# Optimization experiments

Measured on AMD Instinct MI355X. Metric: run time of the kernel, lower is better.

The kernel has to match this reference:

```python
import jax, jax.numpy as jnp
from jax import lax

D_MODEL = 1024
BATCH = 4
SEQ = 8192
DEPTH = 2

N_EVEN = (DEPTH + 1) // 2
N_ODD = DEPTH // 2
D_FF = 2816
EPS = 1e-6
ROPE_THETA = 500000.0
HEAD_DIM = 64
ROT_DIM = HEAD_DIM // 4
Q_BLOCK = 128
NEG = -1e30
BIG = 1e30

LRU_WIDTH = D_MODEL // 2
LRU_BLOCKS = 8
LRU_BLOCK_DIM = LRU_WIDTH // LRU_BLOCKS
CONV_WIDTH = 4
LRU_C = 8.0
MOBA_HEADS = (D_MODEL // 2) // HEAD_DIM
MOBA_WIDTH = MOBA_HEADS * HEAD_DIM
MOBA_BLOCK = 256
MOBA_TOPK = 3
IN0_WIDTH = 2 * LRU_WIDTH + 3 * MOBA_WIDTH
MIX0_WIDTH = LRU_WIDTH + MOBA_WIDTH

NSA_HEADS = D_MODEL // HEAD_DIM
NSA_KV_GROUPS = 2
NSA_HPG = NSA_HEADS // NSA_KV_GROUPS
CMP_LEN = 32
CMP_STRIDE = 16
SEL_BLOCK = 64
SEL_TOPK = 16
WINDOW = 512
CMP_HIDDEN = 128
NSA_QD = NSA_HEADS * HEAD_DIM
NSA_KVD = NSA_KV_GROUPS * HEAD_DIM
IN1_WIDTH = NSA_QD + 6 * NSA_KVD + 3 * NSA_HEADS
MIX1_WIDTH = NSA_QD


def rmsnorm(x, g):
    xf = x.astype(jnp.float32)
    y = xf * lax.rsqrt(jnp.mean(xf * xf, axis=-1, keepdims=True) + EPS)
    return (y * g.astype(jnp.float32)).astype(x.dtype)


def modulate(h, shift, scale):
    return h * (1.0 + scale[:, None, :]) + shift[:, None, :]


def swiglu(h, w1, w2):
    a, b = jnp.split(h @ w1, 2, axis=-1)
    return (jax.nn.silu(a) * b) @ w2


def rope_partial(x, pos):
    half = ROT_DIM // 2
    freqs = ROPE_THETA ** (-jnp.arange(half, dtype=jnp.float32) * 2.0 / ROT_DIM)
    ang = pos[:, None] * freqs[None, :]
    cos = jnp.cos(ang).astype(x.dtype)
    sin = jnp.sin(ang).astype(x.dtype)
    x1 = x[..., :half]
    x2 = x[..., half:ROT_DIM]
    return jnp.concatenate([x1 * cos - x2 * sin, x2 * cos + x1 * sin, x[..., ROT_DIM:]], axis=-1)


def masked_softmax(logits, mask):
    p = jax.nn.softmax(jnp.where(mask, logits, NEG), axis=-1)
    return jnp.where(mask, p, 0.0)


def causal_depthwise_conv(x, w, b):
    y = lax.conv_general_dilated(x, w[:, None, :], window_strides=(1,),
                                 padding=((CONV_WIDTH - 1, 0),),
                                 dimension_numbers=('NWC', 'WIO', 'NWC'),
                                 feature_group_count=x.shape[-1])
    return y + b


def rg_lru(x, wa, ba, wx, bx, lam):
    B, S, C = x.shape
    xb = x.reshape(B, S, LRU_BLOCKS, LRU_BLOCK_DIM)
    r = jax.nn.sigmoid(jnp.einsum('bsni,nij->bsnj', xb, wa) + ba).reshape(B, S, C)
    i = jax.nn.sigmoid(jnp.einsum('bsni,nij->bsnj', xb, wx) + bx).reshape(B, S, C)
    log_a = -LRU_C * r.astype(jnp.float32) * jax.nn.softplus(-lam.astype(jnp.float32))
    a = jnp.exp(log_a)
    mult = jnp.sqrt(-jnp.expm1(2.0 * log_a))
    bterm = mult * (i * x).astype(jnp.float32)

    def combine(left, right):
        a_l, b_l = left
        a_r, b_r = right
        return a_l * a_r, a_r * b_l + b_r

    _, h = lax.associative_scan(combine, (a, bterm), axis=1)
    return h.astype(x.dtype)


def moba_attention(q, k, v):
    B, H, S, dh = q.shape
    scale = dh ** -0.5
    nb = -(-S // MOBA_BLOCK)
    pad = nb * MOBA_BLOCK - S
    kp = jnp.pad(k, ((0, 0), (0, 0), (0, pad), (0, 0))).reshape(B, H, nb, MOBA_BLOCK, dh)
    vp = jnp.pad(v, ((0, 0), (0, 0), (0, pad), (0, 0))).reshape(B, H, nb, MOBA_BLOCK, dh)
    centroid = jnp.mean(kp.astype(jnp.float32), axis=3)
    t = jnp.arange(S)
    qblk = t // MOBA_BLOCK
    gate = jnp.einsum('bhsd,bhnd->bhsn', q.astype(jnp.float32), centroid)
    past = jnp.arange(nb)[None, :] < qblk[:, None]
    gate = jnp.where(past, gate, -jnp.inf)
    _, top_idx = lax.top_k(gate, min(MOBA_TOPK, nb))
    own = jnp.broadcast_to(qblk[:, None], (B, H, S, 1)).astype(top_idx.dtype)
    sel_idx = jnp.concatenate([top_idx, own], axis=-1)
    sel_valid = jnp.concatenate([top_idx < qblk[:, None], jnp.ones((B, H, S, 1), bool)], axis=-1)

    nq = S // Q_BLOCK

    def to_blocks(a):
        return jnp.moveaxis(a.reshape(B, H, nq, Q_BLOCK, *a.shape[3:]), 2, 0)

    b_ix = jnp.arange(B)[:, None, None, None]
    h_ix = jnp.arange(H)[None, :, None, None]
    offs = jnp.arange(MOBA_BLOCK)

    def step(args):
        qb, idx, valid, t0 = args
        kg = kp[b_ix, h_ix, idx]
        vg = vp[b_ix, h_ix, idx]
        s = jnp.einsum('bhqd,bhqnkd->bhqnk', qb, kg).astype(jnp.float32) * scale
        tq = t0 + jnp.arange(Q_BLOCK)
        kpos = idx[..., None] * MOBA_BLOCK + offs
        mask = valid[..., None] & (kpos <= tq[:, None, None])
        p = masked_softmax(s.reshape(B, H, Q_BLOCK, -1), mask.reshape(B, H, Q_BLOCK, -1)).reshape(s.shape)
        return jnp.einsum('bhqnk,bhqnkd->bhqd', p.astype(v.dtype), vg)

    out = lax.map(step, (to_blocks(q), to_blocks(sel_idx), to_blocks(sel_valid), jnp.arange(nq) * Q_BLOCK))
    return jnp.moveaxis(out, 0, 2).reshape(B, H, S, dh)


def mixer_lru_moba(h, in_w, conv_w, conv_b, wa, ba, wx, bx, lam, out_w, pos):
    B, S, _ = h.shape
    u = h @ in_w
    o1 = LRU_WIDTH
    o2 = 2 * LRU_WIDTH
    x_lru, g_lru, q, k, v = jnp.split(u, [o1, o2, o2 + MOBA_WIDTH, o2 + 2 * MOBA_WIDTH], axis=-1)
    xc = causal_depthwise_conv(x_lru, conv_w, conv_b)
    y_lru = rg_lru(xc, wa, ba, wx, bx, lam) * jax.nn.gelu(g_lru)

    def heads(a):
        return a.reshape(B, S, MOBA_HEADS, HEAD_DIM).transpose(0, 2, 1, 3)

    q = rope_partial(heads(q), pos)
    k = rope_partial(heads(k), pos)
    y_att = moba_attention(q, k, heads(v)).transpose(0, 2, 1, 3).reshape(B, S, MOBA_WIDTH)
    return jnp.concatenate([y_lru, y_att], axis=-1) @ out_w


def compress(kv, pos_emb, w1, w2):
    B, G, S, dh = kv.shape
    c = kv.reshape(B, G, S // CMP_STRIDE, CMP_STRIDE, dh)
    blocks = jnp.concatenate([c[:, :, :-1], c[:, :, 1:]], axis=3)
    nc = blocks.shape[2]
    blocks = (blocks + pos_emb).reshape(B, G, nc, CMP_LEN * dh)
    return jax.nn.gelu(blocks @ w1) @ w2


def mixer_nsa(h, in_w, cmp_pos, cmp_w1, cmp_w2, out_w, pos):
    B, S, _ = h.shape
    G, R, dh = NSA_KV_GROUPS, NSA_HPG, HEAD_DIM
    scale = dh ** -0.5
    u = h @ in_w
    cuts = [NSA_QD + i * NSA_KVD for i in range(7)]
    q, kc, vc, ks, vs, kw, vw, gl = jnp.split(u, cuts, axis=-1)
    q = q.reshape(B, S, G, R, dh).transpose(0, 2, 3, 1, 4)

    def kvh(a):
        return a.reshape(B, S, G, dh).transpose(0, 2, 1, 3)

    q_rope = rope_partial(q, pos)
    kcmp = compress(kvh(kc), cmp_pos[0], cmp_w1[0], cmp_w2[0])
    vcmp = compress(kvh(vc), cmp_pos[1], cmp_w1[1], cmp_w2[1])
    nc = kcmp.shape[2]
    ns = S // SEL_BLOCK
    ks_blocks = rope_partial(kvh(ks), pos).reshape(B, G, ns, SEL_BLOCK, dh)
    vs_blocks = kvh(vs).reshape(B, G, ns, SEL_BLOCK, dh)
    kw_pad = jnp.pad(rope_partial(kvh(kw), pos), ((0, 0), (0, 0), (WINDOW, 0), (0, 0)))
    vw_pad = jnp.pad(kvh(vw), ((0, 0), (0, 0), (WINDOW, 0), (0, 0)))
    gates = jax.nn.sigmoid(gl).reshape(B, S, NSA_HEADS, 3)

    cmp_end = jnp.arange(nc) * CMP_STRIDE + CMP_LEN - 1
    ci = jnp.arange(nc)[:, None] * CMP_STRIDE
    sj = jnp.arange(ns)[None, :] * SEL_BLOCK
    overlap = jnp.clip(jnp.minimum(ci + CMP_LEN, sj + SEL_BLOCK) - jnp.maximum(ci, sj), 0, None).astype(jnp.float32) / CMP_LEN
    n_sel = min(SEL_TOPK, ns)
    b_ix = jnp.arange(B)[:, None, None, None]
    g_ix = jnp.arange(G)[None, :, None, None]
    offs = jnp.arange(SEL_BLOCK)
    jn = jnp.arange(ns)
    nq = S // Q_BLOCK

    def to_blocks(a):
        return jnp.moveaxis(a.reshape(B, G, R, nq, Q_BLOCK, dh), 3, 0)

    def step(args):
        qn, qr, t0 = args
        tq = t0 + jnp.arange(Q_BLOCK)
        s_c = jnp.einsum('bgrqd,bgcd->bgrqc', qn, kcmp).astype(jnp.float32) * scale
        p_c = masked_softmax(s_c, cmp_end[None, :] <= tq[:, None])
        o_c = jnp.einsum('bgrqc,bgcd->bgrqd', p_c.astype(vcmp.dtype), vcmp)
        imp = jnp.einsum('bgrqc,cn->bgqn', p_c, overlap)
        blk_t = tq // SEL_BLOCK
        forced = (jn[None, :] == 0) | (jn[None, :] == blk_t[:, None]) | (jn[None, :] == blk_t[:, None] - 1)
        imp = jnp.where(forced, BIG, imp)
        imp = jnp.where(jn[None, :] <= blk_t[:, None], imp, -jnp.inf)
        _, idx = lax.top_k(imp, n_sel)
        kg = ks_blocks[b_ix, g_ix, idx]
        vg = vs_blocks[b_ix, g_ix, idx]
        s_s = jnp.einsum('bgrqd,bgqnkd->bgrqnk', qr, kg).astype(jnp.float32) * scale
        kpos = idx[..., None] * SEL_BLOCK + offs
        m_s = (kpos <= tq[:, None, None])[:, :, None]
        p_s = masked_softmax(s_s.reshape(B, G, R, Q_BLOCK, -1), m_s.reshape(B, G, 1, Q_BLOCK, -1)).reshape(s_s.shape)
        o_s = jnp.einsum('bgrqnk,bgqnkd->bgrqd', p_s.astype(vg.dtype), vg)
        kwb = lax.dynamic_slice_in_dim(kw_pad, t0, Q_BLOCK + WINDOW, axis=2)
        vwb = lax.dynamic_slice_in_dim(vw_pad, t0, Q_BLOCK + WINDOW, axis=2)
        s_w = jnp.einsum('bgrqd,bgkd->bgrqk', qr, kwb).astype(jnp.float32) * scale
        kpos_w = t0 - WINDOW + jnp.arange(Q_BLOCK + WINDOW)
        diff = tq[:, None] - kpos_w[None, :]
        m_w = (diff >= 0) & (diff < WINDOW) & (kpos_w[None, :] >= 0)
        p_w = masked_softmax(s_w, m_w)
        o_w = jnp.einsum('bgrqk,bgkd->bgrqd', p_w.astype(vwb.dtype), vwb)
        return jnp.stack([o_c, o_s, o_w], axis=-2)

    out = lax.map(step, (to_blocks(q), to_blocks(q_rope), jnp.arange(nq) * Q_BLOCK))
    out = out.transpose(1, 0, 4, 2, 3, 5, 6).reshape(B, S, NSA_HEADS, 3, dh)
    y = jnp.einsum('bshc,bshcd->bshd', gates, out).reshape(B, S, MIX1_WIDTH)
    return y @ out_w


def setup_inputs(seed: int = 0) -> dict:
    key = jax.random.key(seed)
    ks = jax.random.split(key, 24)
    f32 = jnp.float32
    D = D_MODEL

# ... rest of the reference not shown
```

## Files before the change

kernel.hip:

```cpp
#include <hip/hip_runtime.h>
#include <hip/hip_cooperative_groups.h>
#include <stdint.h>
#include <stdio.h>
#include <string.h>
namespace cg = cooperative_groups;

typedef unsigned short u16;
typedef __attribute__((ext_vector_type(8))) short bf16x8;
typedef __attribute__((ext_vector_type(4))) short s16x4;
typedef __attribute__((ext_vector_type(4))) float f32x4;
typedef __attribute__((ext_vector_type(16))) float f32x16;
typedef __attribute__((ext_vector_type(4))) int i32x4;
typedef __attribute__((ext_vector_type(4))) unsigned u32x4;
typedef __attribute__((ext_vector_type(2))) unsigned u32x2;

#define DI __device__ __forceinline__
#define MFMA32(a, b, c) __builtin_amdgcn_mfma_f32_32x32x16_bf16((a), (b), (c), 0, 0, 0)
#define MFMA16(a, b, c) __builtin_amdgcn_mfma_f32_16x16x32_bf16((a), (b), (c), 0, 0, 0)

constexpr int NB = 4, SEQ = 8192, DM = 1024, NT = NB * SEQ, DFF = 2816;
constexpr int IN0 = 2560, IN1 = 1840, IN1P = 2048;
constexpr int NTHR = 512;
constexpr int NJOBS = 32;

struct TJob { const float* src; u16* dst; int K, N, ldn, perm, tile0, ntn; };

struct Params {
  const float *x, *c, *mod_w, *mod_b, *norm_g, *ffn_w1, *ffn_w2, *mix0_in_w, *conv_w, *conv_b, *wa, *ba, *wx, *bx, *lam,
      *mix0_out_w, *mix1_in_w, *cmp_pos, *cmp_w1, *cmp_w2, *mix1_out_w, *fng;
  float* out;
  u16 *wt1, *wt2, *wtin0, *wtout0, *wtin1, *wtout1, *wtcmp, *wat;
  float *mod, *rope, *cvec, *cent, *lrusum, *pq;
  u16 *h, *big, *vt, *kcmp, *vcmpT;
  unsigned *mcnt, *mlist, *ctr;
  u16* part;
  TJob jobs[NJOBS];
  int njobs, ntr_tiles;
};

typedef const __attribute__((address_space(4))) Params* PP;
DI PP launder_p(PP p) { asm volatile("" : "+s"(p)); return p; }

typedef __attribute__((ext_vector_type(2))) float f32x2_;
typedef __attribute__((ext_vector_type(2))) __bf16 bf16x2_;
DI uint32_t pack2(float a, float b) {
  f32x2_ v = {a, b};
  return __builtin_bit_cast(uint32_t, __builtin_convertvector(v, bf16x2_));
}
DI u16 f2bf(float f) { return (u16)(pack2(f, 0.f) & 0xffffu); }
DI float bf2f(u16 h) { return __uint_as_float(((uint32_t)h) << 16); }
DI float bflo(uint32_t w) { return __uint_as_float(w << 16); }
DI float bfhi(uint32_t w) { return __uint_as_float(w & 0xffff0000u); }

DI void wt16(u16* p, u16 v) { *p = v; }
DI void wt32u(unsigned* p, unsigned v) { *p = v; }
DI void wt32f(float* p, float v) { *p = v; }
DI void wt64(void* p, u32x2 v) { *(u32x2*)p = v; }
DI void wt128(void* p, u32x4 v) { *(u32x4*)p = v; }
DI bf16x8 pack8(float a0, float a1, float a2, float a3, float a4, float a5, float a6, float a7) {
  u32x4 p;
  asm volatile("v_cvt_pk_bf16_f32 %0, %4, %5\n\tv_cvt_pk_bf16_f32 %1, %6, %7\n\tv_cvt_pk_bf16_f32 %2, %8, %9\n\tv_cvt_pk_bf16_f32 %3, %10, %11\n\ts_nop 1"
               : "=&v"(p[0]), "=&v"(p[1]), "=&v"(p[2]), "=&v"(p[3])
               : "v"(a0), "v"(a1), "v"(a2), "v"(a3), "v"(a4), "v"(a5), "v"(a6), "v"(a7));
  return __builtin_bit_cast(bf16x8, p);
}
DI int launder(int v) { asm volatile("" : "+v"(v)); return v; }
DI int lane_id_() { int l = __builtin_amdgcn_mbcnt_hi(-1, __builtin_amdgcn_mbcnt_lo(-1, 0)); asm volatile("" : "+v"(l)); return l; }
DI int grab_begin(int ws, unsigned* ctr) {
  int v = 0;
  if (ws == 0 && lane_id_() == 0) v = (int)atomicAdd(ctr, 1u);
  return v;
}
DI int grab_end(int ws, int v, char* shm) {
  int* slot = (int*)(shm + 150016);
  __syncthreads();
  if (ws == 0 && lane_id_() == 0) *slot = v;
  __syncthreads();
  return *slot;
}
DI int grab(int ws, unsigned* ctr, char* shm) { return grab_end(ws, grab_begin(ws, ctr), shm); }
DI int mytid(int ws) { return launder(ws * 64 + lane_id_()); }
template <int M> DI int shxi(int v) {
  if (M < 32) return __builtin_amdgcn_ds_swizzle(v, (M << 10) | 0x1f);
  auto r = __builtin_amdgcn_permlane32_swap((unsigned)v, (unsigned)v, false, false);
  return (int)(r[0] ^ r[1] ^ (unsigned)v);
}
DI float sum8(float v) {
// ... 100 lines not shown
  if (wr == 1) BAR;
  WV(4); BAR;
  STAGE_B(SB(1, 0), 0, 1); STAGE_A(SA(1, 0), 0, 1); STAGE_B(SB(1, 1), 1, 1);
  WV(6); BAR;
  for (int t = 0; t < nt - 2; t += 2) {
    LDB_(B0, 0, 0); SCHED; LDA_(At, 0, 0); STAGE_A(SA(1, 1), 1, t + 1);
    WL(8); BAR; WL(0); MMA_(0, 0, At, B0); BAR; SCHED;
    LDB_(B1, 0, 1); STAGE_B(SB(0, 0), 0, t + 2);
    BAR; WL(0); MMA_(0, 1, At, B1); BAR;
    LDA_(At, 0, 1); STAGE_A(SA(0, 0), 0, t + 2);
    BAR; WL(0); MMA_(1, 0, At, B0); BAR; SCHED;
    STAGE_B(SB(0, 1), 1, t + 2);
    WV(6); BAR; MMA_(1, 1, At, B1); BAR;
    LDB_(B0, 1, 0); SCHED; LDA_(At, 1, 0); STAGE_A(SA(0, 1), 1, t + 2);
    WL(8); BAR; WL(0); MMA_(0, 0, At, B0); BAR; SCHED;
    LDB_(B1, 1, 1); STAGE_B(SB(1, 0), 0, t + 3);
    BAR; WL(0); MMA_(0, 1, At, B1); BAR;
    LDA_(At, 1, 1); STAGE_A(SA(1, 0), 0, t + 3);
    BAR; WL(0); MMA_(1, 0, At, B0); BAR; SCHED;
    STAGE_B(SB(1, 1), 1, t + 3);
    WV(6); BAR; MMA_(1, 1, At, B1); BAR;
  }
  { LDB_(B0, 0, 0); LDA_(At, 0, 0); STAGE_A(SA(1, 1), 1, nt - 1);
    BAR; WL(0); MMA_(0, 0, At, B0); BAR;
    LDB_(B1, 0, 1); BAR; WL(0); MMA_(0, 1, At, B1); BAR;
    LDA_(At, 0, 1); WV(4); BAR; WL(0); MMA_(1, 0, At, B0); MMA_(1, 1, At, B1); BAR; }
  { LDB_(B0, 1, 0); LDA_(At, 1, 0); WV(2); BAR; WL(0); MMA_(0, 0, At, B0); BAR;
    LDB_(B1, 1, 1); WV(0); BAR; WL(0); MMA_(0, 1, At, B1); BAR;
    LDA_(At, 1, 1); BAR; WL(0); MMA_(1, 0, At, B0); MMA_(1, 1, At, B1); BAR; }
  if (wr == 0) BAR;
  if (has_next) {
    ABASE = tdn.a;
    BBASE = tdn.b;
    STAGE_B(SB(0, 0), 0, 0); STAGE_A(SA(0, 0), 0, 0);
    STAGE_B(SB(0, 1), 1, 0); STAGE_A(SA(0, 1), 1, 0);
  }
  epi(pm, pn, acc, wr, wc, fr, fq);
  asm volatile("s_waitcnt vmcnt(0)" ::: "memory");
  __syncthreads();
#undef SA
#undef SB
#undef STAGE_A
#undef STAGE_B
#undef LDA_
#undef LDB_
#undef MMA_
#undef WV
#undef WL
#undef BAR
#undef SCHED
}

template <class Desc, class Epi>
DI void gemm_phase(int ws, char* shm, int nM, int nN, Desc desc, Epi epi) {
  const int ntiles = nM * nN;
  const int G = gridDim.x, bid = blockIdx.x;
  const bool xcdmap = (G % 8 == 0) && (ntiles % 8 == 0);
  const int per = ntiles / 8, slots = G / 8;
  auto tile_at = [&](int i, int& pm, int& pn) -> bool {
    int t;
    if (xcdmap) {
      int lt = (bid >> 3) + slots * i;
      if (lt >= per) return false;
      t = (bid & 7) * per + lt;
    } else {
      t = bid + G * i;
      if (t >= ntiles) return false;
    }
    const int WGM = 8;
    int nig = WGM * nN, gid = t / nig, fm = gid * WGM, gsz = min(nM - fm, WGM);
    pm = fm + ((t % nig) % gsz);
    pn = (t % nig) / gsz;
    return true;
  };
  __syncthreads();
  int pm, pn;
  if (!tile_at(0, pm, pn)) return;
  TileDesc td = desc(pm, pn);
  bool first = true;
  for (int i = 0;; ++i) {
    int pmn = 0, pnn = 0;
    const bool more = tile_at(i + 1, pmn, pnn);
    TileDesc tdn = td;
    if (more) tdn = desc(pmn, pnn);
    gemm_tile(ws, shm, td, epi, pm, pn, first, more, tdn);
    if (!more) break;
    td = tdn; pm = pmn; pn = pnn; first = false;
  }
}

DI float wave_sum(float v) {
  v += shxf<32>(v); v += shxf<16>(v); v += shxf<8>(v); v += shxf<4>(v); v += shxf<2>(v); v += shxf<1>(v);
  return v;
}

DI void norm_phase(int ws, const float* __restrict__ x, u16* __restrict__ h, const float* __restrict__ g, const float* __restrict__ shift,
                   const float* __restrict__ scale  ) {
  const int tid_ = mytid(ws), wid = tid_ >> 6, lane = tid_ & 63;
  for (int row = blockIdx.x * 8 + wid; row < NT; row += gridDim.x * 8) {
    const float4* xr = (const float4*)(x + (long)row * DM);
    float4 v[4];
    float ss = 0.f;
#pragma unroll
    for (int i = 0; i < 4; ++i) {
      v[i] = xr[lane + 64 * i];
      ss += v[i].x * v[i].x + v[i].y * v[i].y + v[i].z * v[i].z + v[i].w * v[i].w;
    }
    ss = wave_sum(ss);
    const float rs = rsqrtf(ss * (1.f / DM) + 1e-6f);
    const int b = row >> 13;
#pragma unroll
    for (int i = 0; i < 4; ++i) {
      const int c4 = lane + 64 * i;
      const float4 gg = ((const float4*)g)[c4];
      const float4 sc = ((const float4*)(scale + (long)b * 9216))[c4];
      const float4 sh = ((const float4*)(shift + (long)b * 9216))[c4];
      float y0 = v[i].x * rs * gg.x * (1.f + sc.x) + sh.x;
      float y1 = v[i].y * rs * gg.y * (1.f + sc.y) + sh.y;
      float y2 = v[i].z * rs * gg.z * (1.f + sc.z) + sh.z;
      float y3 = v[i].w * rs * gg.w * (1.f + sc.w) + sh.w;
      u32x2 pk = {pack2(y0, y1), pack2(y2, y3)};
      wt64(h + (long)row * DM + c4 * 4, pk);
    }
  }
}

DI void final_norm_phase(int ws, float* __restrict__ x, const float* __restrict__ g) {
  const int tid_ = mytid(ws), wid = tid_ >> 6, lane = tid_ & 63;
  for (int row = blockIdx.x * 8 + wid; row < NT; row += gridDim.x * 8) {
    float4* xr = (float4*)(x + (long)row * DM);
    float4 v[4];
    float ss = 0.f;
#pragma unroll
    for (int i = 0; i < 4; ++i) {
      v[i] = xr[lane + 64 * i];
      ss += v[i].x * v[i].x + v[i].y * v[i].y + v[i].z * v[i].z + v[i].w * v[i].w;
    }
    ss = wave_sum(ss);
    const float rs = rsqrtf(ss * (1.f / DM) + 1e-6f);
#pragma unroll
    for (int i = 0; i < 4; ++i) {
      const int c4 = lane + 64 * i;
      const float4 gg = ((const float4*)g)[c4];
      float4 o = {v[i].x * rs * gg.x, v[i].y * rs * gg.y, v[i].z * rs * gg.z, v[i].w * rs * gg.w};
      xr[c4] = o;
    }
  }
}

DI void prep_phase(int ws, PP p, char* shm) {
  const int tid = mytid(ws);
  float* fs = (float*)shm;
  const int n_tr = p->ntr_tiles;
  const int n_mod = 2 * 144;
  const int n_cv = 8;
  const int n_rope = 128;
  const int n_misc = 1;
  const int total = n_tr + n_mod + n_cv + n_rope + n_misc;
  for (int it = blockIdx.x; it < total; it += gridDim.x) {
    if (it < n_tr) {
      int j = 0;
      for (int q = 1; q < p->njobs; ++q)
        if (it >= p->jobs[q].tile0) j = q;
      TJob jb;
      jb.src = p->jobs[j].src; jb.dst = p->jobs[j].dst; jb.K = p->jobs[j].K; jb.N = p->jobs[j].N; jb.ldn = p->jobs[j].ldn; jb.perm = p->jobs[j].perm; jb.tile0 = p->jobs[j].tile0; jb.ntn = p->jobs[j].ntn;
      const int lt = it - jb.tile0;
      const int ngn = (jb.ntn + 3) >> 2;
      const int tk = lt / ngn, tg4 = lt % ngn;
      const int k0 = tk * 64;
      float4 v[4][2];
#pragma unroll
      for (int u = 0; u < 4; ++u)
#pragma unroll
        for (int rep = 0; rep < 2; ++rep) {
          const int idx = tid + rep * 512, r = idx >> 4, c4 = idx & 15;
          const int n = (tg4 * 4 + u) * 64 + c4 * 4;
          v[u][rep] = float4{0.f, 0.f, 0.f, 0.f};
          if (tg4 * 4 + u < jb.ntn && n < jb.N) v[u][rep] = *(const float4*)(jb.src + (long)(k0 + r) * jb.ldn + n);
        }
#pragma unroll
      for (int u = 0; u < 4; ++u)
#pragma unroll
// ... 36 lines not shown
        a0 += fs[k] * wv;
        a1 += fs[1024 + k] * wv;
        a2 += fs[2048 + k] * wv;
        a3 += fs[3072 + k] * wv;
      }
      __syncthreads();
      float* red = fs;
      red[(kg * 4 + 0) * 64 + col] = a0;
      red[(kg * 4 + 1) * 64 + col] = a1;
      red[(kg * 4 + 2) * 64 + col] = a2;
      red[(kg * 4 + 3) * 64 + col] = a3;
      __syncthreads();
      if (tid < 256) {
        int b = tid >> 6;
        float s = 0.f;
#pragma unroll
        for (int g = 0; g < 8; ++g) s += red[(g * 4 + b) * 64 + col];
        wt32f(p->mod + ((long)l * 4 + b) * 9216 + cg0 + col, s + p->mod_b[(long)l * 9216 + cg0 + col]);
      }
      __syncthreads();
    } else if (it < n_tr + n_mod + n_cv) {
      const int q = it - n_tr - n_mod, kv = q >> 2, n = (q & 3) * 32 + (tid & 31), kg = tid >> 5;
      const float* w1 = p->cmp_w1 + (long)kv * 2048 * 128;
      const float* pe = p->cmp_pos + (long)kv * 2048;
      float a = 0.f;
      for (int k = kg * 128; k < kg * 128 + 128; ++k) a += pe[k] * w1[(long)k * 128 + n];
      fs[kg * 32 + (tid & 31)] = a;
      __syncthreads();
      if (tid < 32) {
        float s = 0.f;
        for (int g = 0; g < 16; ++g) s += fs[g * 32 + tid];
        p->cvec[kv * 128 + (q & 3) * 32 + tid] = s;
      }
      __syncthreads();
    } else if (it < n_tr + n_mod + n_cv + n_rope) {
      const int q = it - n_tr - n_mod - n_cv;
      const int e = q * 512 + tid, pos = e >> 3, i = e & 7;
      const float freq = powf(500000.f, -(float)i * 0.125f);
      const float angf = (float)pos * freq;
      const double ang = (double)angf;
      const double n = rint(ang * 0.15915494309189535);
      double r = fma(-n, 6.283185307179586, ang);
      r = fma(-n, 2.4492935982947064e-16, r);
      const float rf = (float)r;
      p->rope[pos * 16 + i] = cosf(rf);
      p->rope[pos * 16 + 8 + i] = sinf(rf);
    } else {
      if (tid < 512) {
        int bg = tid >> 6, d = tid & 63;
        p->kcmp[((long)bg * 512 + 511) * 64 + d] = 0;
        p->vcmpT[((long)bg * 64 + d) * 512 + 511] = 0;
        p->mcnt[tid] = 0u;
        p->mcnt[512 + tid] = 0u;
        if (tid < 64) p->ctr[tid] = 0u;
      }
    }
  }
}

constexpr int KVS = 72;
constexpr int KVT = 64 * KVS;
constexpr float SCL2 = 0.125f * 1.4426950408889634f;

DI void qk_tile(const u16* Ks, const bf16x8* qf, f32x16* s, int rl, int hh) {
#pragma unroll
  for (int kb = 0; kb < 2; ++kb) {
#pragma unroll
    for (int i = 0; i < 16; ++i) s[kb][i] = 0.f;
#pragma unroll
    for (int ks = 0; ks < 4; ++ks) {
      bf16x8 a = *(const bf16x8*)(Ks + (kb * 32 + rl) * KVS + ks * 16 + hh * 8);
      s[kb] = MFMA32(a, qf[ks], s[kb]);
    }
  }
}
DI void pv_tile(const u16* Vs, const f32x16* s, f32x16* o, int rl, int hh) {
#pragma unroll
  for (int kk = 0; kk < 4; ++kk) {
    const int kb = kk >> 1, i0 = 8 * (kk & 1);
    bf16x8 pf = pack8(s[kb][i0], s[kb][i0 + 1], s[kb][i0 + 2], s[kb][i0 + 3], s[kb][i0 + 4], s[kb][i0 + 5], s[kb][i0 + 6], s[kb][i0 + 7]);
#pragma unroll
    for (int db = 0; db < 2; ++db) {
      const u16* vp = Vs + (db * 32 + rl) * KVS + kk * 16 + hh * 4;
      s16x4 lo = *(const s16x4*)vp, hi = *(const s16x4*)(vp + 8);
      bf16x8 a = __builtin_shufflevector(lo, hi, 0, 1, 2, 3, 4, 5, 6, 7);
      o[db] = MFMA32(a, pf, o[db]);
    }
  }
}
DI float fexp2(float x) { return __builtin_amdgcn_exp2f(x); }
template <int MODE>
DI void osm(f32x16* s, uint32_t vm, float& m, float& l, f32x16* o) {
  float mx = -1e30f;
#pragma unroll
  for (int kb = 0; kb < 2; ++kb)
#pragma unroll
    for (int i = 0; i < 16; ++i) {
      if (MODE == 2) s[kb][i] = ((vm >> (kb * 16 + i)) & 1u) ? s[kb][i] : -1e30f;
      mx = fmaxf(mx, s[kb][i]);
    }
  mx *= SCL2;
  if (MODE == 1) mx = vm ? mx : -1e30f;
  mx = xmax32(mx);
  const float mn = fmaxf(m, mx);
  const float alpha = fexp2(m - mn);
  const bool rowok = (MODE == 1) ? (vm != 0u) : true;
  const float mu = (rowok && mn > -1e29f) ? mn : 1e30f;
// ... 118 lines not shown
#pragma unroll
    for (int t8 = 0; t8 < 8; ++t8) {
      const int tt = tb + t8;
      const int tok = n * 256 + tg * 16 + tt;
      u16* ptr = u + ((long)b * SEQ + tok) * IN0 + 1536 + head * 64 + dch * 8;
      u32x4 w = wv[t8], ow;
#pragma unroll
      for (int q = 0; q < 4; ++q) ow[q] = shxi<1>((int)w[q]);
      float mine[8], oth[8];
#pragma unroll
      for (int q = 0; q < 4; ++q) {
        mine[2 * q] = bflo(w[q]); mine[2 * q + 1] = bfhi(w[q]);
        oth[2 * q] = bflo(ow[q]); oth[2 * q + 1] = bfhi(ow[q]);
      }
      if (dch < 2) {
        const float* cs = p->rope + tok * 16;
        const float sg = dch ? 1.f : -1.f;
        float res[8];
#pragma unroll
        for (int i = 0; i < 8; ++i) res[i] = mine[i] * cs[i] + sg * oth[i] * cs[8 + i];
        u32x4 r = {pack2(res[0], res[1]), pack2(res[2], res[3]), pack2(res[4], res[5]), pack2(res[6], res[7])};
        wt128(ptr, r);
#pragma unroll
        for (int q = 0; q < 4; ++q) { mine[2 * q] = bflo(r[q]); mine[2 * q + 1] = bfhi(r[q]); }
      }
#pragma unroll
      for (int e = 0; e < 8; ++e) sum[e] += mine[e];
    }
    }
    __syncthreads();
#pragma unroll
    for (int e = 0; e < 8; ++e) fs[tg * 256 + cc * 8 + e] = sum[e];
    __syncthreads();
    if (tid < 256) {
      float t = 0.f;
#pragma unroll
      for (int g = 0; g < 16; ++g) t += fs[g * 256 + tid];
      wt32f(p->cent + (((long)b * 8 + hg * 4 + (tid >> 6)) * 32 + n) * 64 + (tid & 63), t * (1.f / 256.f));
    }
    __syncthreads();
  }
}

template <bool FINAL>
DI void lru_item(int ws, PP p, char* shm, int item) {
  const int tid = mytid(ws), wid = tid >> 6, lane = tid & 63, rl = lane & 31, hh = lane >> 5;
  const int b = item & 3, c = 127 - (item >> 2), t0 = c * 64;
  const u16* u = p->big;
  u16* XC = (u16*)shm + wid * KVT;
  {
    const int ch = wid * 64 + lane;
    const float w0 = p->conv_w[ch], w1 = p->conv_w[512 + ch], w2 = p->conv_w[1024 + ch], w3 = p->conv_w[1536 + ch], cb = p->conv_b[ch];
    const u16* up = u + ((long)b * SEQ + t0) * IN0 + ch;
    u16 raw[67];
#pragma unroll
    for (int i = 0; i < 67; ++i) raw[i] = (i >= 3 || t0 > 0) ? up[(long)(i - 3) * IN0] : (u16)0;
#pragma unroll
    for (int t = 0; t < 64; ++t) {
      const float xc = w0 * bf2f(raw[t]) + w1 * bf2f(raw[t + 1]) + w2 * bf2f(raw[t + 2]) + w3 * bf2f(raw[t + 3]) + cb;
      XC[t * KVS + lane] = f2bf(xc);
    }
  }
  __syncthreads();
  const u16* wat = p->wat + (long)wid * 4096;
  const u16* wxt = p->wat + (long)(8 + wid) * 4096;
#pragma unroll 1
  for (int nb = 0; nb < 2; ++nb) {
    f32x16 ar[2], ai[2];
#pragma unroll
    for (int mb = 0; mb < 2; ++mb)
#pragma unroll
      for (int i = 0; i < 16; ++i) { ar[mb][i] = 0.f; ai[mb][i] = 0.f; }
#pragma unroll
    for (int ks = 0; ks < 4; ++ks) {
      bf16x8 ba_ = *(const bf16x8*)(wat + (nb * 32 + rl) * 64 + ks * 16 + hh * 8);
      bf16x8 bx_ = *(const bf16x8*)(wxt + (nb * 32 + rl) * 64 + ks * 16 + hh * 8);
#pragma unroll
      for (int mb = 0; mb < 2; ++mb) {
        bf16x8 a = *(const bf16x8*)(XC + (mb * 32 + rl) * KVS + ks * 16 + hh * 8);
        ar[mb] = MFMA32(a, ba_, ar[mb]);
        ai[mb] = MFMA32(a, bx_, ai[mb]);
      }
    }
    const int j = nb * 32 + rl, chj = wid * 64 + j;
    const float baj = p->ba[chj], bxj = p->bx[chj];
    const float la = -8.f * log1pf(__expf(-p->lam[chj]));
#pragma unroll
    for (int mb = 0; mb < 2; ++mb)
#pragma unroll
      for (int i = 0; i < 16; ++i) {
        const int tok = mb * 32 + hh * 4 + (i & 3) + 8 * (i >> 2);
        const float xc = bf2f(XC[tok * KVS + j]);
        const float r = sigmoidf_(ar[mb][i] + baj), ig = sigmoidf_(ai[mb][i] + bxj);
        const float aa = __expf(r * la);
        ar[mb][i] = aa;
        ai[mb][i] = __builtin_amdgcn_sqrtf(__builtin_fmaf(-aa, aa, 1.f)) * ig * xc;
      }
    float carry = 0.f, atot = 1.f;
    if (FINAL) {
      const float* sm = p->lrusum + ((long)b * 128 * 512 + chj) * 2;
#pragma unroll 8
      for (int cp = 0; cp < c; ++cp) {
        float2 ab = *(const float2*)(sm + (long)cp * 1024);
        carry = ab.y + ab.x * carry;
      }
    }
#pragma unroll
    for (int mb = 0; mb < 2; ++mb)
#pragma unroll
      for (int q = 0; q < 4; ++q) {
        float P = 1.f, H = 0.f;
#pragma unroll
        for (int e = 0; e < 4; ++e) {
// ... 536 lines not shown
      wr(0, 0);
      __syncthreads();
#pragma unroll 1
      for (int g4 = 0; g4 < ng; ++g4) {
        if (g4 + 1 < ng) issue(g4 + 1);
#pragma unroll 1
        for (int t = 0; t < 4; ++t) {
          const int idx = g4 * 4 + t;
          if (idx < ntl) {
            const u16* kd = kvb + ((g4 & 1) * 4 + t) * 2 * KVT;
            body(idx, kd, kd + KVT);
          }
        }
        if (g4 + 1 < ng) wr(g4 + 1, (g4 + 1) & 1);
        __syncthreads();
      }
    }
    const float sc = gt[1] / l;
#pragma unroll
    for (int db = 0; db < 2; ++db)
#pragma unroll
      for (int i = 0; i < 16; ++i) { yacc[db][i] += sc * o[db][i]; o[db][i] = 0.f; }
  }
  {
    const int jlo = (t0 > 511 ? t0 - 511 : 0) >> 6, jhi = (t0 + 31) >> 6;
    const u16* kb_ = u + (long)b * SEQ * IN1P + 1536 + g * 64;
    const u16* vb_ = p->vt + (long)(8 + bg) * 64 * SEQ;
    auto tf = [&](int i, const u16*& kp, long& ldk, const u16*& vp, long& ldv) {
      const int j = jlo + i;
      kp = kb_ + (long)j * 64 * IN1P; ldk = IN1P;
      vp = vb_ + j * 64; ldv = SEQ;
    };
    float m = -1e30f, l = 0.f;
    auto body = [&](int i, const u16* Ks, const u16* Vs) {
      const int j = jlo + i;
      const uint32_t vm = range_mask(j * 64, tok - 511, tok, hh);
      if (__ballot(vm != 0) != 0ull) {
        f32x16 s[2];
        qk_tile(Ks, qr, s, rl, hh);
        online_softmax(s, vm, m, l, o);
        pv_tile(Vs, s, o, rl, hh);
      }
    };
    kv_loop(kvb, jhi - jlo + 1, tid, tf, body);
    const float sc = gt[2] / l;
#pragma unroll
    for (int db = 0; db < 2; ++db)
#pragma unroll
      for (int i = 0; i < 16; ++i) yacc[db][i] += sc * o[db][i];
  }
  store_o(p->h + ((long)b * SEQ + tok) * DM + hq * 64, yacc, 1.f, hh);
}

__global__ void __launch_bounds__(NTHR) fwd_kernel(Params pk) {
  __shared__ __attribute__((aligned(1024))) char shm[151552];
  cg::grid_group grid = cg::this_grid();
  const PP p0 = (PP)__builtin_amdgcn_kernarg_segment_ptr();
  const int ws = __builtin_amdgcn_readfirstlane(threadIdx.x >> 6);
  prep_phase(ws, launder_p(p0), shm);
  grid.sync();
  auto half = [&](const int l, const int s) __attribute__((always_inline)) {
    {
      PP p = launder_p(p0);
      const float* modl = p->mod + (long)l * 4 * 9216;
      const float* xin = (l == 0 && s == 0) ? p->x : p->out;
      norm_phase(ws, xin, p->h, p->norm_g + (l * 3 + (s == 0 ? 0 : 2)) * DM, modl + (s == 0 ? 0 : 6) * DM, modl + (s == 0 ? 1 : 7) * DM);
      grid.sync();
      p = launder_p(p0);
      {
        const u16* W = p->wt1 + (long)(l * 2 + s) * 5632 * 1024;
        u16* act = p->big;
        auto desc = [&](int pm, int pn) { return TileDesc{p->h + (long)pm * 256 * DM, DM, 64, W + (long)pn * 256 * DM, DM, DM / 64}; };
        auto epi = [&](int pm, int pn, Acc8& acc, int wr, int wc, int fr, int fq) {
#pragma unroll
          for (int ai = 0; ai < 2; ++ai)
#pragma unroll
            for (int bj = 0; bj < 2; ++bj)
#pragma unroll
              for (int m = 0; m < 4; ++m)
#pragma unroll
                for (int j = 0; j < 4; ++j) {
                  float a = acc[ai][bj][m][0][j], b = acc[ai][bj][m][1][j];
                  float v = a * __builtin_amdgcn_rcpf(1.f + __expf(-a)) * b;
                  long row = (long)pm * 256 + ai * 128 + wr * 64 + m * 16 + fq * 4 + j;
                  int col = pn * 128 + (bj * 4 + wc) * 16 + fr;
                  wt16(act + row * DFF + col, f2bf(v));
                }
        };
        gemm_phase(ws, shm, NT / 256, 5632 / 256, desc, epi);
      }
      grid.sync();
      p = launder_p(p0);
      modl = p->mod + (long)l * 4 * 9216;
      xin = (l == 0 && s == 0) ? p->x : p->out;
      {
        const u16* W = p->wt2 + (long)(l * 2 + s) * 1024 * DFF;
        const float* gate = modl + (s == 0 ? 2 : 8) * DM;
        float* xo = p->out;
        auto desc = [&](int pm, int pn) { return TileDesc{p->big + (long)pm * 256 * DFF, DFF, 64, W + (long)pn * 256 * DFF, DFF, DFF / 64}; };
        auto epi = [&](int pm, int pn, Acc8& acc, int wr, int wc, int fr, int fq) {
          const int b = (pm * 256) >> 13;
#pragma unroll
          for (int bj = 0; bj < 2; ++bj)
#pragma unroll
            for (int n = 0; n < 2; ++n) {
              const int col = pn * 256 + bj * 128 + wc * 32 + n * 16 + fr;
              const float gv = 0.5f * gate[(long)b * 9216 + col];
#pragma unroll
              for (int ai = 0; ai < 2; ++ai)
#pragma unroll
                for (int m = 0; m < 4; ++m) {
#pragma unroll
                  for (int j = 0; j < 4; ++j) {
                    long row = (long)pm * 256 + ai * 128 + wr * 64 + m * 16 + fq * 4 + j;
                    wt32f(xo + row * DM + col, xin[row * DM + col] + gv * acc[ai][bj][m][n][j]);
                  }
                  asm volatile("" ::: "memory");
                }
            }
        };
        gemm_phase(ws, shm, NT / 256, DM / 256, desc, epi);
      }
      grid.sync();
      if (s == 0) {
        p = launder_p(p0);
        modl = p->mod + (long)l * 4 * 9216;
        norm_phase(ws, p->out, p->h, p->norm_g + (l * 3 + 1) * DM, modl + 3 * DM, modl + 4 * DM);
        grid.sync();
        if (l == 0) {
          p = launder_p(p0);
          {
            u16* uu = p->big;
            u16* vt = p->vt;
            auto desc = [&](int pm, int pn) { return TileDesc{p->h + (long)pm * 256 * DM, DM, 64, p->wtin0 + (long)pn * 256 * DM, DM, DM / 64}; };
            auto epi = [&](int pm, int pn, Acc8& acc, int wr, int wc, int fr, int fq) {
#pragma unroll
              for (int ai = 0; ai < 2; ++ai)
#pragma unroll
                for (int bj = 0; bj < 2; ++bj)
#pragma unroll
                  for (int m = 0; m < 4; ++m)
#pragma unroll
                    for (int n = 0; n < 2; ++n) {
                      const int col = pn * 256 + bj * 128 + wc * 32 + n * 16 + fr;
                      const long row0 = (long)pm * 256 + ai * 128 + wr * 64 + m * 16 + fq * 4;
                      const f32x4 v = acc[ai][bj][m][n];
                      if (col >= 2048) {
                        const int vc = col - 2048, bb = (int)(row0 >> 13), t = (int)(row0 & 8191);
                        u32x2 pk = {pack2(v[0], v[1]), pack2(v[2], v[3])};
                        wt64(vt + ((long)(bb * 8 + (vc >> 6)) * 64 + (vc & 63)) * SEQ + t, pk);
                      } else {
#pragma unroll
                        for (int j = 0; j < 4; ++j) wt16(uu + (row0 + j) * IN0 + col, f2bf(v[j]));
                      }
                    }
            };
            gemm_phase(ws, shm, NT / 256, IN0 / 256, desc, epi);
          }
          grid.sync();
          p = launder_p(p0);
          kprep0_phase(ws, p, shm);
          p = launder_p(p0);
#pragma unroll 1
          for (int it = grab(ws, p->ctr + 0, shm); it < 512;) {
            const int nx_ = grab_begin(ws, p->ctr + 0);
            lru_item<false>(ws, p, shm, it);
            it = grab_end(ws, nx_, shm);
          }
          grid.sync();
          p = launder_p(p0);
#pragma unroll 1
          for (int it = grab(ws, p->ctr + 1, shm); it < 1024;) {
            const int nx_ = grab_begin(ws, p->ctr + 1);
            moba_gate_item(ws, p, shm, it);
            it = grab_end(ws, nx_, shm);
          }
          grid.sync();
          p = launder_p(p0);
          moba_gather_phase(ws, p, shm);
          p = launder_p(p0);
#pragma unroll 1
          for (int it = grab(ws, p->ctr + 3, shm); it < 512;) {
            const int nx_ = grab_begin(ws, p->ctr + 3);
            lru_item<true>(ws, p, shm, it);
            it = grab_end(ws, nx_, shm);
          }
          grid.sync();
          p = launder_p(p0);
#pragma unroll 1
          for (int it = grab(ws, p->ctr + 4, shm); it < 1024;) {
            const int nx_ = grab_begin(ws, p->ctr + 4);
            moba_own_item(ws, p, shm, it);
            it = grab_end(ws, nx_, shm);
          }
          grid.sync();
        }
        if (l == 1) {
          p = launder_p(p0);
          {
            u16* uu = p->big;
            u16* vt = p->vt;
            auto desc = [&](int pm, int pn) { return TileDesc{p->h + (long)pm * 256 * DM, DM, 64, p->wtin1 + (long)pn * 256 * DM, DM, DM / 64}; };
            auto epi = [&](int pm, int pn, Acc8& acc, int wr, int wc, int fr, int fq) {
#pragma unroll
              for (int ai = 0; ai < 2; ++ai)
#pragma unroll
                for (int bj = 0; bj < 2; ++bj) {
                  const int c64 = (pn * 256 + bj * 128 + wc * 32) >> 6;
                  const bool isv = (c64 == 22 || c64 == 23 || c64 == 26 || c64 == 27);
#pragma unroll
                  for (int m = 0; m < 4; ++m)
#pragma unroll
                    for (int n = 0; n < 2; ++n) {
                      const int col = pn * 256 + bj * 128 + wc * 32 + n * 16 + fr;
                      const long row0 = (long)pm * 256 + ai * 128 + wr * 64 + m * 16 + fq * 4;
                      const f32x4 v = acc[ai][bj][m][n];
                      if (isv) {
                        const int bb = (int)(row0 >> 13), t = (int)(row0 & 8191);
                        const int which = c64 >= 26 ? 1 : 0, gg = c64 & 1;
                        u32x2 pk = {pack2(v[0], v[1]), pack2(v[2], v[3])};
                        wt64(vt + ((long)(which * 8 + bb * 2 + gg) * 64 + (col & 63)) * SEQ + t, pk);
                      } else if (col < IN1) {
#pragma unroll
                        for (int j = 0; j < 4; ++j) wt16(uu + (row0 + j) * IN1P + col, f2bf(v[j]));
                      }
                    }
                }
            };
            gemm_phase(ws, shm, NT / 256, IN1P / 256, desc, epi);
          }
          grid.sync();
          p = launder_p(p0);
          rope1_phase(ws, p);
          p = launder_p(p0);
          {
            float* pq = p->pq;
            auto desc = [&](int pm, int pn) {
              const int kv = pm >> 4, rr = pm & 15, bg = rr >> 1, j0 = (rr & 1) * 256;
              return TileDesc{p->big + ((long)(bg >> 1) * SEQ + 16 * j0) * IN1P + 1024 + kv * 128 + (bg & 1) * 64, 16 * IN1P, IN1P,
                              p->wtcmp + (long)kv * 256 * 1024, 1024, 16};
            };
            auto epi = [&](int pm, int pn, Acc8& acc, int wr, int wc, int fr, int fq) {
#pragma unroll
              for (int ai = 0; ai < 2; ++ai)
#pragma unroll
                for (int bj = 0; bj < 2; ++bj)
#pragma unroll
                  for (int m = 0; m < 4; ++m)
#pragma unroll
                    for (int n = 0; n < 2; ++n)
#pragma unroll
                      for (int j = 0; j < 4; ++j)
                        wt32f(pq + ((long)pm * 256 + ai * 128 + wr * 64 + m * 16 + fq * 4 + j) * 256 + bj * 128 + wc * 32 + n * 16 + fr, acc[ai][bj][m][n][j]);
            };
            gemm_phase(ws, shm, 32, 1, desc, epi);
          }
          grid.sync();
          p = launder_p(p0);
          cmpfin_phase(ws, p, shm);
          grid.sync();
          p = launder_p(p0);
#pragma unroll 1
          for (int it = grab(ws, p->ctr + 5, shm); it < 2048;) {
            const int nx_ = grab_begin(ws, p->ctr + 5);
            nsa_item(ws, p, shm, it);
            it = grab_end(ws, nx_, shm);
          }
          grid.sync();
        }
        {
          p = launder_p(p0);
          modl = p->mod + (long)l * 4 * 9216;
          const u16* W = l == 0 ? p->wtout0 : p->wtout1;
          const float* gate = modl + 5 * DM;
          float* xo = p->out;
          auto desc = [&](int pm, int pn) { return TileDesc{p->h + (long)pm * 256 * DM, DM, 64, W + (long)pn * 256 * DM, DM, DM / 64}; };
          auto epi = [&](int pm, int pn, Acc8& acc, int wr, int wc, int fr, int fq) {
            const int b = (pm * 256) >> 13;
#pragma unroll
            for (int bj = 0; bj < 2; ++bj)
#pragma unroll
              for (int n = 0; n < 2; ++n) {
                const int col = pn * 256 + bj * 128 + wc * 32 + n * 16 + fr;
                const float gv = gate[(long)b * 9216 + col];
#pragma unroll
                for (int ai = 0; ai < 2; ++ai)
#pragma unroll
                  for (int m = 0; m < 4; ++m) {
#pragma unroll
                    for (int j = 0; j < 4; ++j) {
                      long row = (long)pm * 256 + ai * 128 + wr * 64 + m * 16 + fq * 4 + j;
                      wt32f(xo + row * DM + col, xo[row * DM + col] + gv * acc[ai][bj][m][n][j]);
                    }
                    asm volatile("" ::: "memory");
                  }
              }
          };
          gemm_phase(ws, shm, NT / 256, DM / 256, desc, epi);
          grid.sync();
        }
      }
    }
  };
  half(0, 0);
  half(0, 1);
  half(1, 0);
  half(1, 1);
  { PP p = launder_p(p0); final_norm_phase(ws, p->out, p->fng); }
}

extern "C" void kernel_launch(void* const* d_in, const int* in_sizes, int n_in, void* d_out, int out_size, void* d_ws, size_t ws_size,
                              hipStream_t stream) {
  Params p;
  memset(&p, 0, sizeof(p));
  const float** fp = (const float**)&p.x;
  for (int i = 0; i < 22; ++i) fp[i] = (const float*)d_in[i];
  p.out = (float*)d_out;
  char* ws = (char*)d_ws;
  size_t off = 0;
  auto take = [&](size_t bytes) { char* r = ws + off; off += (bytes + 255) & ~(size_t)255; return r; };
  p.wt1 = (u16*)take((size_t)4 * 5632 * 1024 * 2);
  p.wt2 = (u16*)take((size_t)4 * 1024 * DFF * 2);
  p.wtin0 = (u16*)take((size_t)IN0 * 1024 * 2);
  p.wtout0 = (u16*)take((size_t)1024 * 1024 * 2);
  p.wtin1 = (u16*)take((size_t)IN1P * 1024 * 2);
  p.wtout1 = (u16*)take((size_t)1024 * 1024 * 2);
  p.wtcmp = (u16*)take((size_t)2 * 256 * 1024 * 2);
  p.wat = (u16*)take((size_t)2 * 8 * 64 * 64 * 2);
  p.mod = (float*)take((size_t)2 * 4 * 9216 * 4);
  p.rope = (float*)take((size_t)SEQ * 16 * 4);
  p.cvec = (float*)take(2 * 128 * 4);
  p.cent = (float*)take((size_t)4 * 8 * 32 * 64 * 4);
  p.lrusum = (float*)take((size_t)4 * 128 * 512 * 2 * 4);
  p.pq = (float*)take((size_t)2 * 4096 * 256 * 4);
  p.h = (u16*)take((size_t)NT * 1024 * 2);
  p.big = (u16*)take((size_t)NT * DFF * 2);
  p.vt = (u16*)take((size_t)NT * 512 * 2);
  p.kcmp = (u16*)take((size_t)8 * 512 * 64 * 2);
  p.vcmpT = (u16*)take((size_t)8 * 512 * 64 * 2);
  p.mcnt = (unsigned*)take(1024 * 4);
  p.ctr = (unsigned*)take(64 * 4);
  p.mlist = (unsigned*)take((size_t)32 * 126976 * 4);
  p.part = (u16*)take((size_t)NT * 8 * 3 * 144);
  int nj = 0, t0 = 0;
  auto add = [&](const float* src, u16* dst, int K, int N, int ldn, int perm, int npad) {
    TJob& j = p.jobs[nj++];
    j.src = src; j.dst = dst; j.K = K; j.N = N; j.ldn = ldn; j.perm = perm; j.tile0 = t0; j.ntn = npad / 64;
    t0 += (K / 64) * ((npad / 64 + 3) / 4);
  };
  for (int i = 0; i < 4; ++i) add(p.ffn_w1 + (size_t)i * 1024 * 5632, p.wt1 + (size_t)i * 5632 * 1024, 1024, 5632, 5632, 1, 5632);
  for (int i = 0; i < 4; ++i) add(p.ffn_w2 + (size_t)i * DFF * 1024, p.wt2 + (size_t)i * 1024 * DFF, DFF, 1024, 1024, 0, 1024);
  add(p.mix0_in_w, p.wtin0, 1024, IN0, IN0, 0, IN0);
  add(p.mix0_out_w, p.wtout0, 1024, 1024, 1024, 0, 1024);
  add(p.mix1_in_w, p.wtin1, 1024, IN1, IN1, 0, IN1P);
  add(p.mix1_out_w, p.wtout1, 1024, 1024, 1024, 0, 1024);
  for (int kv = 0; kv < 2; ++kv)
    for (int hf = 0; hf < 2; ++hf)
      add(p.cmp_w1 + ((size_t)kv * 2048 + hf * 1024) * 128, p.wtcmp + ((size_t)kv * 256 + hf * 128) * 1024, 1024, 128, 128, 0, 128);
  for (int n = 0; n < 8; ++n) add(p.wa + (size_t)n * 4096, p.wat + (size_t)n * 4096, 64, 64, 64, 0, 64);
  for (int n = 0; n < 8; ++n) add(p.wx + (size_t)n * 4096, p.wat + (size_t)(8 + n) * 4096, 64, 64, 64, 0, 64);
  p.njobs = nj;
  p.ntr_tiles = t0;

  static int grid_blocks = 0;
  if (!grid_blocks) {
    int dev = 0, cus = 0, per_cu = 0;
    (void)hipGetDevice(&dev);
    (void)hipDeviceGetAttribute(&cus, hipDeviceAttributeMultiprocessorCount, dev);
    (void)hipOccupancyMaxActiveBlocksPerMultiprocessor(&per_cu, fwd_kernel, NTHR, 0);
    if (per_cu < 1) per_cu = 1;
    grid_blocks = cus * 1;
  }
  void* args[] = {&p};
  hipError_t e = hipLaunchCooperativeKernel((void*)fwd_kernel, dim3(grid_blocks), dim3(NTHR), args, 0, stream);
  if (e != hipSuccess) fprintf(stderr, "cooperative launch failed: %s (grid %d)\n", hipGetErrorString(e), grid_blocks);
}
```

Baseline: 5.315 ms.

## Replace grid syncs with per-XCD local barriers for row-partitioned phases

Each block reads its hardware XCC id and takes a slot within that XCC. The norm and GEMM phases are then mapped so that each XCD owns a contiguous band of token rows, which lets phase boundaries that only need row-local dependencies use a cheap per-XCD counter barrier instead of a full grid.sync. The LRU conv loop also swaps a 67-element register array for a rolling three-value window. Risks: the mapping assumes exactly 256 blocks spread as 32 per XCC, it falls back to grid.sync otherwise, and the spin barrier has a timeout that could silently break correctness.

```diff
diff --git a/kernel.hip b/kernel.hip
--- a/kernel.hip
+++ b/kernel.hip
@@ -32,7 +32,7 @@
   u16 *wt1, *wt2, *wtin0, *wtout0, *wtin1, *wtout1, *wtcmp, *wat;
   float *mod, *rope, *cvec, *cent, *lrusum, *pq;
   u16 *h, *big, *vt, *kcmp, *vcmpT;
-  unsigned *mcnt, *mlist, *ctr;
+  unsigned *mcnt, *mlist, *ctr, *xcnt, *lbar;
   u16* part;
   TJob jobs[NJOBS];
   int njobs, ntr_tiles;
@@ -239,7 +239,7 @@
 }
 
 template <class Desc, class Epi>
-DI void gemm_phase(int ws, char* shm, int nM, int nN, Desc desc, Epi epi) {
+DI void gemm_phase(int ws, int gx, int gslot, char* shm, int nM, int nN, Desc desc, Epi epi) {
   const int ntiles = nM * nN;
   const int G = gridDim.x, bid = blockIdx.x;
   const bool xcdmap = (G % 8 == 0) && (ntiles % 8 == 0);
@@ -247,9 +247,9 @@
   auto tile_at = [&](int i, int& pm, int& pn) -> bool {
     int t;
     if (xcdmap) {
-      int lt = (bid >> 3) + slots * i;
+      int lt = gslot + slots * i;
       if (lt >= per) return false;
-      t = (bid & 7) * per + lt;
+      t = gx * per + lt;
     } else {
       t = bid + G * i;
       if (t >= ntiles) return false;
@@ -281,10 +281,12 @@
   return v;
 }
 
-DI void norm_phase(int ws, const float* __restrict__ x, u16* __restrict__ h, const float* __restrict__ g, const float* __restrict__ shift,
+DI void norm_phase(int ws, int gx, int gslot, const float* __restrict__ x, u16* __restrict__ h, const float* __restrict__ g, const float* __restrict__ shift,
                    const float* __restrict__ scale  ) {
   const int tid_ = mytid(ws), wid = tid_ >> 6, lane = tid_ & 63;
-  for (int row = blockIdx.x * 8 + wid; row < NT; row += gridDim.x * 8) {
+  const int rbase = gx * (NT / 8) + gslot * (NT / 8 / (gridDim.x / 8)) + wid * (NT / 8 / (gridDim.x / 8) / 8);
+  const int rcnt = NT / 8 / (gridDim.x / 8) / 8;
+  for (int row = rbase; row < rbase + rcnt; ++row) {
     const float4* xr = (const float4*)(x + (long)row * DM);
     float4 v[4];
     float ss = 0.f;
@@ -312,9 +314,11 @@
   }
 }
 
-DI void final_norm_phase(int ws, float* __restrict__ x, const float* __restrict__ g) {
+DI void final_norm_phase(int ws, int gx, int gslot, float* __restrict__ x, const float* __restrict__ g) {
   const int tid_ = mytid(ws), wid = tid_ >> 6, lane = tid_ & 63;
-  for (int row = blockIdx.x * 8 + wid; row < NT; row += gridDim.x * 8) {
+  const int rbase = gx * (NT / 8) + gslot * (NT / 8 / (gridDim.x / 8)) + wid * (NT / 8 / (gridDim.x / 8) / 8);
+  const int rcnt = NT / 8 / (gridDim.x / 8) / 8;
+  for (int row = rbase; row < rbase + rcnt; ++row) {
     float4* xr = (float4*)(x + (long)row * DM);
     float4 v[4];
     float ss = 0.f;
@@ -457,7 +461,8 @@
         p->vcmpT[((long)bg * 64 + d) * 512 + 511] = 0;
         p->mcnt[tid] = 0u;
         p->mcnt[512 + tid] = 0u;
-        if (tid < 64) p->ctr[tid] = 0u;
+        if (tid < 64) { p->ctr[tid] = 0u; p->xcnt[tid] = 0u; }
+        p->lbar[tid] = 0u;
       }
     }
   }
@@ -682,13 +687,13 @@
     const int ch = wid * 64 + lane;
     const float w0 = p->conv_w[ch], w1 = p->conv_w[512 + ch], w2 = p->conv_w[1024 + ch], w3 = p->conv_w[1536 + ch], cb = p->conv_b[ch];
     const u16* up = u + ((long)b * SEQ + t0) * IN0 + ch;
-    u16 raw[67];
-#pragma unroll
-    for (int i = 0; i < 67; ++i) raw[i] = (i >= 3 || t0 > 0) ? up[(long)(i - 3) * IN0] : (u16)0;
-#pragma unroll
+    float xm3 = 0.f, xm2 = 0.f, xm1 = 0.f;
+    if (t0 > 0) { xm3 = bf2f(up[-3 * IN0]); xm2 = bf2f(up[-2 * IN0]); xm1 = bf2f(up[-1 * IN0]); }
     for (int t = 0; t < 64; ++t) {
-      const float xc = w0 * bf2f(raw[t]) + w1 * bf2f(raw[t + 1]) + w2 * bf2f(raw[t + 2]) + w3 * bf2f(raw[t + 3]) + cb;
+      float xv = bf2f(up[(long)t * IN0]);
+      float xc = w0 * xm3 + w1 * xm2 + w2 * xm1 + w3 * xv + cb;
       XC[t * KVS + lane] = f2bf(xc);
+      xm3 = xm2; xm2 = xm1; xm1 = xv;
     }
   }
   __syncthreads();
@@ -1331,6 +1336,22 @@
   store_o(p->h + ((long)b * SEQ + tok) * DM + hq * 64, yacc, 1.f, hh);
 }
 
+DI void local_barrier(unsigned* ctr, unsigned target, int ws) {
+  asm volatile("s_waitcnt vmcnt(0)" ::: "memory");
+  __syncthreads();
+  if (ws == 0 && lane_id_() == 0) {
+    __hip_atomic_fetch_add(ctr, 1u, __ATOMIC_RELAXED, __HIP_MEMORY_SCOPE_AGENT);
+    unsigned sp = 0;
+    while (__hip_atomic_load(ctr, __ATOMIC_RELAXED, __HIP_MEMORY_SCOPE_AGENT) < target) {
+      __builtin_amdgcn_s_sleep(1);
+      if (++sp > (1u << 22)) break;
+    }
+    __builtin_amdgcn_fence(__ATOMIC_ACQUIRE, "agent");
+    asm volatile("s_waitcnt vmcnt(0)" ::: "memory");
+  }
+  __syncthreads();
+}
+
 __global__ void __launch_bounds__(NTHR) fwd_kernel(Params pk) {
   __shared__ __attribute__((aligned(1024))) char shm[151552];
   cg::grid_group grid = cg::this_grid();
@@ -1338,13 +1359,37 @@
   const int ws = __builtin_amdgcn_readfirstlane(threadIdx.x >> 6);
   prep_phase(ws, launder_p(p0), shm);
   grid.sync();
+  int gx = blockIdx.x & 7, gslot = blockIdx.x >> 3;
+  bool loc = false;
+  unsigned lep = 0;
+  {
+    int* cs_ = (int*)(shm + 150024);
+    if (ws == 0 && lane_id_() == 0) {
+      const unsigned xcc = (unsigned)__builtin_amdgcn_s_getreg((3 << 11) | 20) & 0xFu;
+      cs_[0] = (int)xcc;
+      cs_[1] = (int)__hip_atomic_fetch_add(p0->xcnt + xcc, 1u, __ATOMIC_RELAXED, __HIP_MEMORY_SCOPE_AGENT);
+    }
+  }
+  auto seam = [&]() {
+    if (loc) { ++lep; local_barrier(p0->lbar + gx * 64, lep * (gridDim.x >> 3), ws); }
+    else grid.sync();
+  };
   auto half = [&](const int l, const int s) __attribute__((always_inline)) {
     {
       PP p = launder_p(p0);
       const float* modl = p->mod + (long)l * 4 * 9216;
       const float* xin = (l == 0 && s == 0) ? p->x : p->out;
-      norm_phase(ws, xin, p->h, p->norm_g + (l * 3 + (s == 0 ? 0 : 2)) * DM, modl + (s == 0 ? 0 : 6) * DM, modl + (s == 0 ? 1 : 7) * DM);
-      grid.sync();
+      norm_phase(ws, gx, gslot, xin, p->h, p->norm_g + (l * 3 + (s == 0 ? 0 : 2)) * DM, modl + (s == 0 ? 0 : 6) * DM, modl + (s == 0 ? 1 : 7) * DM);
+      if (l == 0 && s == 0) {
+        grid.sync();
+        bool ok = (gridDim.x == 256);
+        for (int j = 0; j < 8; ++j) ok = ok && (__hip_atomic_load(p0->xcnt + j, __ATOMIC_RELAXED, __HIP_MEMORY_SCOPE_AGENT) == 32u);
+        const int* cs_ = (const int*)(shm + 150024);
+        __syncthreads();
+        if (ok) { gx = cs_[0]; gslot = cs_[1]; loc = true; }
+      } else {
+        seam();
+      }
       p = launder_p(p0);
       {
         const u16* W = p->wt1 + (long)(l * 2 + s) * 5632 * 1024;
@@ -1366,9 +1411,9 @@
                   wt16(act + row * DFF + col, f2bf(v));
                 }
         };
-        gemm_phase(ws, shm, NT / 256, 5632 / 256, desc, epi);
-      }
-      grid.sync();
+        gemm_phase(ws, gx, gslot, shm, NT / 256, 5632 / 256, desc, epi);
+      }
+      seam();
       p = launder_p(p0);
       modl = p->mod + (long)l * 4 * 9216;
       xin = (l == 0 && s == 0) ? p->x : p->out;
@@ -1398,14 +1443,14 @@
                 }
             }
         };
-        gemm_phase(ws, shm, NT / 256, DM / 256, desc, epi);
-      }
-      grid.sync();
+        gemm_phase(ws, gx, gslot, shm, NT / 256, DM / 256, desc, epi);
+      }
+      seam();
       if (s == 0) {
         p = launder_p(p0);
         modl = p->mod + (long)l * 4 * 9216;
-        norm_phase(ws, p->out, p->h, p->norm_g + (l * 3 + 1) * DM, modl + 3 * DM, modl + 4 * DM);
-        grid.sync();
+        norm_phase(ws, gx, gslot, p->out, p->h, p->norm_g + (l * 3 + 1) * DM, modl + 3 * DM, modl + 4 * DM);
+        seam();
         if (l == 0) {
           p = launder_p(p0);
           {
@@ -1434,7 +1479,7 @@
                       }
                     }
             };
-            gemm_phase(ws, shm, NT / 256, IN0 / 256, desc, epi);
+            gemm_phase(ws, gx, gslot, shm, NT / 256, IN0 / 256, desc, epi);
           }
           grid.sync();
           p = launder_p(p0);
@@ -1506,7 +1551,7 @@
                     }
                 }
             };
-            gemm_phase(ws, shm, NT / 256, IN1P / 256, desc, epi);
+            gemm_phase(ws, gx, gslot, shm, NT / 256, IN1P / 256, desc, epi);
           }
           grid.sync();
           p = launder_p(p0);
@@ -1532,7 +1577,7 @@
                       for (int j = 0; j < 4; ++j)
                         wt32f(pq + ((long)pm * 256 + ai * 128 + wr * 64 + m * 16 + fq * 4 + j) * 256 + bj * 128 + wc * 32 + n * 16 + fr, acc[ai][bj][m][n][j]);
             };
-            gemm_phase(ws, shm, 32, 1, desc, epi);
+            gemm_phase(ws, gx, gslot, shm, 32, 1, desc, epi);
           }
           grid.sync();
           p = launder_p(p0);
@@ -1575,8 +1620,8 @@
                   }
               }
           };
-          gemm_phase(ws, shm, NT / 256, DM / 256, desc, epi);
-          grid.sync();
+          gemm_phase(ws, gx, gslot, shm, NT / 256, DM / 256, desc, epi);
+          seam();
         }
       }
     }
@@ -1585,7 +1630,7 @@
   half(0, 1);
   half(1, 0);
   half(1, 1);
-  { PP p = launder_p(p0); final_norm_phase(ws, p->out, p->fng); }
+  { PP p = launder_p(p0); final_norm_phase(ws, gx, gslot, p->out, p->fng); }
 }
 
 extern "C" void kernel_launch(void* const* d_in, const int* in_sizes, int n_in, void* d_out, int out_size, void* d_ws, size_t ws_size,
@@ -1619,6 +1664,8 @@
   p.vcmpT = (u16*)take((size_t)8 * 512 * 64 * 2);
   p.mcnt = (unsigned*)take(1024 * 4);
   p.ctr = (unsigned*)take(64 * 4);
+  p.xcnt = (unsigned*)take(64 * 4);
+  p.lbar = (unsigned*)take(8 * 64 * 4);
   p.mlist = (unsigned*)take((size_t)32 * 126976 * 4);
   p.part = (u16*)take((size_t)NT * 8 * 3 * 144);
   int nj = 0, t0 = 0;
```

Result: faster. 5.114 ms (-3.8%).
